# Optimization experiments

Measured on AMD Instinct MI355X. Metric: run time of the kernel, lower is better.

The kernel has to match this reference:

```python
"""YOCO-style hybrid decoder trunk: gated DeltaNet layers, then differential-attention layers sharing one K/V.

Layers [0, DEPTH//2) use gated DeltaNet linear attention (chunked). Each has a combined q/k/v/z/beta/alpha
projection, a causal depthwise conv on q/k/v, L2-normalised q/k, per-head decay and a gated per-head RMSNorm.
The residual stream after the last DeltaNet layer (including its MLP) is projected once to a shared K/V.
Layers [DEPTH//2, DEPTH) use causal NoPE differential attention on that K/V, each with its own query
projection, lambda and sub-LN. Every layer ends with a squared-ReLU MLP. Each sub-layer is post-normalised:
x <- LayerNorm(alpha*x + f(x)).

Input x: (BATCH, SEQ, D_MODEL) float32. Output: (BATCH, SEQ, D_MODEL).
"""
import math
import jax, jax.numpy as jnp
from jax import lax

D_MODEL = 2048
BATCH = 8
SEQ = 4096
DEPTH = 4

N_A_LAYERS = DEPTH // 2
N_B_LAYERS = DEPTH - N_A_LAYERS
GDN_HEADS = 16
GDN_DK = 128
GDN_DV = 128
GDN_QK_WIDTH = GDN_HEADS * GDN_DK
GDN_V_WIDTH = GDN_HEADS * GDN_DV
GDN_CONV_CH = 2 * GDN_QK_WIDTH + GDN_V_WIDTH
GDN_PROJ = GDN_CONV_CH + GDN_V_WIDTH + 2 * GDN_HEADS
CONV_WIDTH = 4
CHUNK = 64
GDN_EPS = 1e-6
DIFF_HEADS = 16
DIFF_DK = D_MODEL // DIFF_HEADS // 2
DIFF_DV = 2 * DIFF_DK
DIFF_Q_WIDTH = 2 * DIFF_HEADS * DIFF_DK
DIFF_V_WIDTH = DIFF_HEADS * DIFF_DV
Q_BLOCK = 128
SUBLN_EPS = 1e-5
D_FF = 4 * D_MODEL
ALPHA = (2 * DEPTH) ** 0.25
BETA = (8 * DEPTH) ** -0.25
LN_EPS = 1e-5


def layer_norm(x, g, b):
    xf = x.astype(jnp.float32)
    mu = jnp.mean(xf, axis=-1, keepdims=True)
    var = jnp.mean(jnp.square(xf - mu), axis=-1, keepdims=True)
    return ((xf - mu) * lax.rsqrt(var + LN_EPS) * g + b).astype(x.dtype)


def rms_norm(x, w, eps):
    xf = x.astype(jnp.float32)
    return (xf * lax.rsqrt(jnp.mean(jnp.square(xf), axis=-1, keepdims=True) + eps) * w).astype(x.dtype)


def l2_normalize(x):
    xf = x.astype(jnp.float32)
    return xf * lax.rsqrt(jnp.sum(jnp.square(xf), axis=-1, keepdims=True) + GDN_EPS)


def causal_conv_silu(u, w):
    S = u.shape[1]
    K = w.shape[0]
    up = jnp.pad(u, ((0, 0), (K - 1, 0), (0, 0)))
    y = up[:, 0:S] * w[0]
    for j in range(1, K):
        y = y + up[:, j:j + S] * w[j]
    return jax.nn.silu(y)


def gated_delta_rule_chunked(q, k, v, g, beta):
    """q,k: [B,H,S,dk] (unit-norm k, scaled q); v: [B,H,S,dv]; g (log decay), beta: [B,H,S].
    Recurrence S_t = exp(g_t) S_{t-1} (I - beta_t k_t k_t^T) + beta_t k_t v_t^T, o_t = S_t^T q_t."""
    B, H, S, dk = q.shape
    dv = v.shape[-1]
    N = S // CHUNK
    q = q.reshape(B, H, N, CHUNK, dk)
    k = k.reshape(B, H, N, CHUNK, dk)
    v = v.reshape(B, H, N, CHUNK, dv)
    beta = beta.reshape(B, H, N, CHUNK)
    g = jnp.cumsum(g.reshape(B, H, N, CHUNK), axis=-1)
    causal = jnp.tril(jnp.ones((CHUNK, CHUNK), dtype=bool))
    strict = jnp.tril(jnp.ones((CHUNK, CHUNK), dtype=bool), k=-1)
    decay = jnp.exp(jnp.where(causal, g[..., :, None] - g[..., None, :], -jnp.inf))
    k_beta = k * beta[..., None]
    lower = jnp.where(strict, jnp.einsum('bhnid,bhnjd->bhnij', k_beta, k) * decay, 0.0)
    tri = lower + jnp.eye(CHUNK, dtype=lower.dtype)
    rhs = jnp.concatenate([v * beta[..., None], k_beta * jnp.exp(g)[..., None]], axis=-1)
    sol = lax.linalg.triangular_solve(tri, rhs, left_side=True, lower=True, unit_diagonal=True)
    u, w = sol[..., :dv], sol[..., dv:]
    attn_intra = jnp.einsum('bhnid,bhnjd->bhnij', q, k) * decay

    def step(state, inp):
        q_n, k_n, u_n, w_n, g_n, a_n = inp
        v_new = u_n - jnp.einsum('bhck,bhkv->bhcv', w_n, state)
        o = (jnp.einsum('bhck,bhkv->bhcv', q_n * jnp.exp(g_n)[..., None], state)
             + jnp.einsum('bhij,bhjv->bhiv', a_n, v_new))
        g_last = g_n[..., -1]
        state = (state * jnp.exp(g_last)[..., None, None]
                 + jnp.einsum('bhck,bhcv->bhkv', k_n * jnp.exp(g_last[..., None] - g_n)[..., None], v_new))
        return state, o

    to_front = lambda t: jnp.moveaxis(t, 2, 0)
    xs = (to_front(q), to_front(k), to_front(u), to_front(w), to_front(g), to_front(attn_intra))
    state0 = jnp.zeros((B, H, dk, dv), jnp.float32)
    _, o = lax.scan(step, state0, xs)
    return jnp.moveaxis(o, 0, 2).reshape(B, H, S, dv)


def gated_deltanet(x, w_in, conv_w, a_log, dt_bias, norm_w, w_out):
    B, S, _ = x.shape
    p = x @ w_in
    qkv = causal_conv_silu(p[..., :GDN_CONV_CH], conv_w)
    z = p[..., GDN_CONV_CH:GDN_CONV_CH + GDN_V_WIDTH]
    b = p[..., GDN_CONV_CH + GDN_V_WIDTH:GDN_CONV_CH + GDN_V_WIDTH + GDN_HEADS]
    a = p[..., GDN_CONV_CH + GDN_V_WIDTH + GDN_HEADS:]
    q = l2_normalize(qkv[..., :GDN_QK_WIDTH].reshape(B, S, GDN_HEADS, GDN_DK)) * (GDN_DK ** -0.5)
    k = l2_normalize(qkv[..., GDN_QK_WIDTH:2 * GDN_QK_WIDTH].reshape(B, S, GDN_HEADS, GDN_DK))
    v = qkv[..., 2 * GDN_QK_WIDTH:].reshape(B, S, GDN_HEADS, GDN_DV).astype(jnp.float32)
    beta = jax.nn.sigmoid(b.astype(jnp.float32))
    g = -jnp.exp(a_log.astype(jnp.float32)) * jax.nn.softplus(a.astype(jnp.float32) + dt_bias.astype(jnp.float32))
    tr = lambda t: jnp.swapaxes(t, 1, 2)
    o = gated_delta_rule_chunked(tr(q), tr(k), tr(v), tr(g), tr(beta))
    o = jnp.swapaxes(o, 1, 2).astype(x.dtype)
    o = rms_norm(o, norm_w, GDN_EPS) * jax.nn.silu(z.reshape(B, S, GDN_HEADS, GDN_DV))
    return o.reshape(B, S, GDN_V_WIDTH) @ w_out


def shared_kv(x, w_kv):
    B, S, _ = x.shape
    kv = x @ w_kv
    k = kv[..., :DIFF_Q_WIDTH].reshape(B, S, DIFF_HEADS, 2, DIFF_DK).transpose(0, 2, 3, 1, 4)
    v = kv[..., DIFF_Q_WIDTH:].reshape(B, S, DIFF_HEADS, DIFF_DV).transpose(0, 2, 1, 3)
    return k, v


def diff_attention(x, w_q, lam_params, subln_w, w_o, k_sh, v_sh, lambda_init):
    B, S, _ = x.shape
    nb = S // Q_BLOCK
    q = (x @ w_q).reshape(B, S, DIFF_HEADS, 2, DIFF_DK).transpose(0, 2, 3, 1, 4)
    qb = q.reshape(B, DIFF_HEADS, 2, nb, Q_BLOCK, DIFF_DK).transpose(3, 0, 1, 2, 4, 5)
    lp = lam_params.astype(jnp.float32)
    lam = jnp.exp(jnp.sum(lp[0] * lp[1])) - jnp.exp(jnp.sum(lp[2] * lp[3])) + lambda_init
    k_pos = jnp.arange(S)
    scale = DIFF_DK ** -0.5

    def block(args):
        q_i, i = args
        s = jnp.einsum('bhcqd,bhckd->bhcqk', q_i, k_sh).astype(jnp.float32) * scale
        q_pos = i * Q_BLOCK + jnp.arange(Q_BLOCK)
        s = jnp.where(k_pos[None, :] <= q_pos[:, None], s, -jnp.inf)
        p = jax.nn.softmax(s, axis=-1)
        attn = p[:, :, 0] - lam * p[:, :, 1]
        return jnp.einsum('bhqk,bhkv->bhqv', attn.astype(v_sh.dtype), v_sh)

    o = lax.map(block, (qb, jnp.arange(nb)))
    o = o.transpose(1, 2, 0, 3, 4).reshape(B, DIFF_HEADS, S, DIFF_DV)
    o = rms_norm(o, subln_w, SUBLN_EPS) * (1.0 - lambda_init)
    return o.transpose(0, 2, 1, 3).reshape(B, S, DIFF_V_WIDTH) @ w_o


def sq_relu_mlp(x, w_up, w_down):
    return jnp.square(jax.nn.relu(x @ w_up)) @ w_down


def setup_inputs(seed: int = 0) -> dict:
    key = jax.random.key(seed)
    ks = jax.random.split(key, 16)
    nrm = lambda k, shape, scale: jax.random.normal(k, shape, jnp.float32) * scale
    x = nrm(ks[0], (BATCH, SEQ, D_MODEL), 1.0)
    gdn_w_in = nrm(ks[1], (N_A_LAYERS, D_MODEL, GDN_PROJ), D_MODEL ** -0.5)
    gdn_conv_w = nrm(ks[2], (N_A_LAYERS, CONV_WIDTH, GDN_CONV_CH), CONV_WIDTH ** -0.5)
    gdn_a_log = jnp.log(jax.random.uniform(ks[3], (N_A_LAYERS, GDN_HEADS), jnp.float32, 1.0, 16.0))
    dt = jnp.exp(jax.random.uniform(ks[4], (N_A_LAYERS, GDN_HEADS), jnp.float32, math.log(1e-3), math.log(1e-1)))
    gdn_dt_bias = dt + jnp.log(-jnp.expm1(-dt))
    gdn_norm_w = 1.0 + nrm(ks[5], (N_A_LAYERS, GDN_DV), 0.02)
    gdn_w_out = nrm(ks[6], (N_A_LAYERS, GDN_V_WIDTH, D_MODEL), GDN_V_WIDTH ** -0.5 * BETA)
    diff_w_q = nrm(ks[7], (N_B_LAYERS, D_MODEL, DIFF_Q_WIDTH), D_MODEL ** -0.5)
    diff_lambda = nrm(ks[8], (N_B_LAYERS, 4, DIFF_DK), 0.1)
    diff_subln_w = 1.0 + nrm(ks[9], (N_B_LAYERS, DIFF_DV), 0.02)
    diff_w_o = nrm(ks[10], (N_B_LAYERS, DIFF_V_WIDTH, D_MODEL), DIFF_V_WIDTH ** -0.5 * BETA)
    shared_w_kv = nrm(ks[11], (D_MODEL, DIFF_Q_WIDTH + DIFF_V_WIDTH), D_MODEL ** -0.5)
    mlp_w_up = nrm(ks[12], (DEPTH, D_MODEL, D_FF), D_MODEL ** -0.5)
    mlp_w_down = nrm(ks[13], (DEPTH, D_FF, D_MODEL), D_FF ** -0.5 * BETA)
    ln_g = 1.0 + nrm(ks[14], (DEPTH, 2, D_MODEL), 0.02)
    ln_b = nrm(ks[15], (DEPTH, 2, D_MODEL), 0.02)
    return {"x": x, "gdn_w_in": gdn_w_in, "gdn_conv_w": gdn_conv_w, "gdn_a_log": gdn_a_log,
            "gdn_dt_bias": gdn_dt_bias, "gdn_norm_w": gdn_norm_w, "gdn_w_out": gdn_w_out,
            "diff_w_q": diff_w_q, "diff_lambda": diff_lambda, "diff_subln_w": diff_subln_w,
            "diff_w_o": diff_w_o, "shared_w_kv": shared_w_kv, "mlp_w_up": mlp_w_up,
            "mlp_w_down": mlp_w_down, "ln_g": ln_g, "ln_b": ln_b}


def reference(x, gdn_w_in, gdn_conv_w, gdn_a_log, gdn_dt_bias, gdn_norm_w, gdn_w_out,
              diff_w_q, diff_lambda, diff_subln_w, diff_w_o, shared_w_kv, mlp_w_up,
              mlp_w_down, ln_g, ln_b):
    k_sh = None
    v_sh = None
    for l in range(DEPTH):
        if l < N_A_LAYERS:
            h = gated_deltanet(x, gdn_w_in[l], gdn_conv_w[l], gdn_a_log[l], gdn_dt_bias[l],
                               gdn_norm_w[l], gdn_w_out[l])
        else:
            j = l - N_A_LAYERS
            lambda_init = 0.8 - 0.6 * math.exp(-0.3 * l)
            h = diff_attention(x, diff_w_q[j], diff_lambda[j], diff_subln_w[j], diff_w_o[j],
                               k_sh, v_sh, lambda_init)
        x = layer_norm(ALPHA * x + h, ln_g[l, 0], ln_b[l, 0])
        x = layer_norm(ALPHA * x + sq_relu_mlp(x, mlp_w_up[l], mlp_w_down[l]), ln_g[l, 1], ln_b[l, 1])
        if l == N_A_LAYERS - 1:
            k_sh, v_sh = shared_kv(x, shared_w_kv)
    return x
```

## Files before the change

kernel.hip:

```cpp
#include <hip/hip_runtime.h>
#include <hip/hip_bf16.h>
#include <cstdio>
#include <cstdint>
#include <cmath>

namespace pg8 {
#define PG8_LAS __attribute__((address_space(3)))
typedef unsigned short bf16_t;
typedef short bf16x8 __attribute__((ext_vector_type(8)));
typedef float f32x4 __attribute__((ext_vector_type(4)));
typedef unsigned u32x4 __attribute__((ext_vector_type(4)));
constexpr int BM = 256, BK = 64, HALF = 128, HTB = HALF * BK * 2  , STAGE_BYTES = 8 * HTB, NXCD = 8, WGM = 8;

__host__ __device__ __forceinline__ int lds_byte(int r, int c) { const int st = (r >> 4) * 2 + (c >> 5), rr = r & 15, cc = c & 31, ob = rr * 64 + cc * 2; return st * 1024 + (ob ^ (((ob >> 9) & 1) << 5)); }
__host__ __device__ __forceinline__ void stage_rc(int b, int& R, int& C) { const int st = b / 1024, sb = b % 1024, swz = sb ^ (((sb >> 9) & 1) << 5); R = (st >> 1) * 16 + swz / 64; C = (st & 1) * 32 + (swz % 64) / 2; }
__host__ __device__ __forceinline__ int perm32(int rho) { const int n = rho >> 4, i = rho & 15; return 8 * (i >> 2) + 4 * n + (i & 3); }

struct Unit { int pm, pn; };
struct Gemm { const bf16_t* A; const bf16_t* Bt; int M, N, K, lda; };

struct StaticOrder {
    int nM, nN, nwg, G, c;
    __host__ __device__ void init(int M, int N, int G_, int c_) { nM = M / BM; nN = N / BM; nwg = nM * nN; G = G_; c = c_; }
    __host__ __device__ bool next(int i, Unit& u) const {
// ... 333 lines not shown
    SBAR(); \
    GAPB(o[0]=__builtin_amdgcn_mfma_f32_32x32x16_bf16(PAF(0),VFR(0),o[0],0,0,0), C0,0); \
    GAPB(o[1]=__builtin_amdgcn_mfma_f32_32x32x16_bf16(PAF(0),VFR(4),o[1],0,0,0), C0,4); \
    KRD(GL,0); GAPB(o[0]=__builtin_amdgcn_mfma_f32_32x32x16_bf16(PAF(1),VFR(1),o[0],0,0,0), C0,8); \
    KRD(GL,1); GAPB(o[1]=__builtin_amdgcn_mfma_f32_32x32x16_bf16(PAF(1),VFR(5),o[1],0,0,0), C0,12); \
    KRD(GL,2); GAPB(o[0]=__builtin_amdgcn_mfma_f32_32x32x16_bf16(PAF(2),VFR(2),o[0],0,0,0), C1,0); \
    KRD(GL,3); GAPB(o[1]=__builtin_amdgcn_mfma_f32_32x32x16_bf16(PAF(2),VFR(6),o[1],0,0,0), C1,4); \
    GAPB(o[0]=__builtin_amdgcn_mfma_f32_32x32x16_bf16(PAF(3),VFR(3),o[0],0,0,0), C1,8); \
    GAPB(o[1]=__builtin_amdgcn_mfma_f32_32x32x16_bf16(PAF(3),VFR(7),o[1],0,0,0), C1,12); \
    }while(0)
  int t=1;
  #undef CMASK
  #define CMASK(P0,P1,t) do{}while(0)
  for(;t+5<NT;t+=2){
    STEP(pB0,pB1,pA0,pA1,t,true,true,true);     WAIT_BAR(2); RESC(); ROT();
    STEP(pA0,pA1,pB0,pB1,t+1,true,true,true);   WAIT_BAR(2); RESC(); ROT();
  }
  #undef CMASK
  #define CMASK(P0,P1,t) do{int jb_=(t)-(NT-4); if(jb_>=0)cmask(P0,P1,jb_,qrel,hi);}while(0)
  #define ENDW(tt) do{ if((tt)+3<NT){WAIT_BAR(2);} else if((tt)+2<NT){WAIT_BAR(1);} else {WAIT_BAR(0);} }while(0)
  for(;t+1<NT;t+=2){
    STEP(pB0,pB1,pA0,pA1,t,(t+3<NT),(t+1<NT),(t+1<NT));       ENDW(t);   RESC(); ROT();
    STEP(pA0,pA1,pB0,pB1,t+1,(t+4<NT),(t+2<NT),(t+2<NT));     ENDW(t+1); RESC(); ROT();
  }
  STEP(pB0,pB1,pA0,pA1,NT-1,false,false,false); RESC();
  { float sacc=pB0[0]+pB0[1]; _Pragma("unroll") for(int r=2;r<16;++r)sacc+=pB0[r]; _Pragma("unroll") for(int r=0;r<16;++r)sacc+=pB1[r]; l_reg+=sacc;
    pw0=(u32x4){PKW(pB0,0),PKW(pB0,2),PKW(pB0,4),PKW(pB0,6)};pw1=(u32x4){PKW(pB0,8),PKW(pB0,10),PKW(pB0,12),PKW(pB0,14)};pw2=(u32x4){PKW(pB1,0),PKW(pB1,2),PKW(pB1,4),PKW(pB1,6)};pw3=(u32x4){PKW(pB1,8),PKW(pB1,10),PKW(pB1,12),PKW(pB1,14)};
    SBAR(); pv(o,vb0+sl_cur,PAF(0),PAF(1),PAF(2),PAF(3)); }
  #undef PKW
  #undef PAF
  #undef VFR
  #undef PIN
  #undef MX3
  #undef GAPA
  #undef GAPB
  #undef EX
  #undef VRD
  #undef KRD
  #undef STEP
  #undef ENDW
  {auto rr=__builtin_amdgcn_permlane32_swap(__float_as_uint(l_reg),__float_as_uint(l_reg),false,false);l_reg=__uint_as_float(rr[0])+__uint_as_float(rr[1]);}
  if(hi==0)wsf[32+r32]=l_reg;asm volatile("s_waitcnt lgkmcnt(0)":::"memory");
  float rli[16];
  #pragma unroll
  for(int r=0;r<16;++r)rli[r]=__builtin_amdgcn_rcpf(wsf[32+crow(r,hi)]);
  bf16*Ow=O+(rowbase+q0+wid*QBLK)*DM+ocol;
  { bf16*stg=(bf16*)(shm+LDS_OST)+wid*2048;
    #pragma unroll
    for(int r=0;r<16;++r){const int orow=crow(r,hi);
      #pragma unroll
      for(int d0=0;d0<2;++d0)stg[orow*64+d0*32+r32]=__float2bfloat16(o[d0][r]*rli[r]);}
    asm volatile("s_waitcnt lgkmcnt(0)":::"memory");
    #pragma unroll
    for(int i=0;i<4;++i){const int row=i*8+(lane>>3),ch=lane&7; const u32x4 v=*(const u32x4*)(stg+row*64+ch*8); ATTN_STORE16(Ow+(long)row*DM+ch*8,v);} }
  asm volatile("s_waitcnt lgkmcnt(0)\n\ts_barrier":::"memory");
  #undef DMA_K
  #undef DMA_V
  #undef CMASK
  #undef START
  #undef RESC
  #undef ROT
}
constexpr int ATTN_LDS_BYTES=LDS_BYTES;
struct AttnTensors { const bf16* Q; const bf16* K; const bf16* V; bf16* O0; bf16* O1; };
struct AttnUnit { int b, h, c, e, qb; };
struct StaticOrder {
  int vcu, G;
  __device__ __forceinline__ explicit StaticOrder(int grid,int block):vcu((grid%8==0)?(block%8)*(grid/8)+block/8:block),G(grid){}
  __device__ __forceinline__ bool next(int i,AttnUnit&u)const{ const int per=32; const int trip=vcu+(i/per)*G; if(trip>=BATCH*16*2)return false; const int j=i%per;
    u.b=trip>>5; u.h=(trip>>1)&15; u.c=trip&1; u.e=j>>4; u.qb=15-(j&15); return true; }
  __device__ __forceinline__ void a_ready(const AttnUnit&)const{}
  __device__ __forceinline__ void done(const AttnUnit&)const{}
};
template<class Sched,int THRL=8> __device__ __forceinline__ void attn_phase(char*lds,const AttnTensors&T,const Sched&S){
  AttnUnit u;
  for(int i=0;S.next(i,u);++i){ S.a_ready(u); attn_unit<THRL>(u.b,u.h*128+u.c*64,u.h*128+u.e*64,u.h*128+u.e*64,u.qb,T.Q,T.K,T.V,u.c?T.O1:T.O0,lds); S.done(u); }
}
#undef SBAR
#undef WAIT_BAR
}

constexpr int NWAVES = 8;
#ifndef MK_PER_PHASE
#define MK_PER_PHASE 1
#endif

constexpr int BATCH = 8, SEQ = 4096, DMODEL = 2048, MROWS = BATCH * SEQ, DFF = 8192, NHEADS = 16, HD = 128;
constexpr int GDN_PROJ = 8224, GDN_MAIN = 8192, CONVC = 6144, NCG = MROWS / 64;
constexpr float ALPHA_RES = 1.6817928305074292f;
constexpr float LN_EPS = 1e-5f, GDN_EPS = 1e-6f, SUBLN_EPS = 1e-5f;
constexpr int N_PHASES = 39;

constexpr size_t MiB = 1u << 20;
constexpr size_t WS_CTL = 0, CTL_ZERO_BYTES = 1 * MiB;
constexpr size_t WS_ONES = 1 * MiB, WS_ZEROS = WS_ONES + 8192, WS_MU = WS_ONES + 65536, WS_RSTD = WS_MU + 131072;
constexpr size_t WS_BETA = 2 * MiB, WS_G = 4 * MiB;
constexpr size_t WS_HALO = 9 * MiB;
constexpr size_t WS_WA = 27 * MiB, WS_WB = 60 * MiB;
constexpr size_t WS_ATTN = 27 * MiB;
constexpr size_t WS_XB = 92 * MiB;
constexpr size_t WS_Y = 220 * MiB;
constexpr size_t WS_R1 = 476 * MiB;
constexpr size_t WS_END = 988 * MiB;
constexpr size_t QTR = 128 * MiB;
constexpr int CW_TMO = 0;
constexpr int CW_BAR = 4096;

constexpr int RING_OFF = 0, RING_BYTES = 131072;
constexpr int LDSCTL_OFF = RING_BYTES, MISC_OFF = LDSCTL_OFF + 320;
constexpr int LDS_BYTES = 147456;
static_assert(MISC_OFF + 128 <= LDS_BYTES, "LDS map");

#define GAS __attribute__((address_space(1)))
#define LAS __attribute__((address_space(3)))
typedef unsigned short bf16;
typedef unsigned v4u __attribute__((ext_vector_type(4)));
typedef unsigned v2u __attribute__((ext_vector_type(2)));
typedef float f32x4 __attribute__((ext_vector_type(4)));
typedef float f32x16 __attribute__((ext_vector_type(16)));
typedef short bf16x8 __attribute__((ext_vector_type(8)));
typedef GAS unsigned gu32;
typedef GAS unsigned long long gu64;
#define RLX_AGENT __ATOMIC_RELAXED, __HIP_MEMORY_SCOPE_AGENT
#define LDS_WAIT() asm volatile("s_waitcnt lgkmcnt(0)" ::: "memory")
#define VM_WAIT() asm volatile("s_waitcnt vmcnt(0)" ::: "memory")
#define WG_BAR() asm volatile("s_waitcnt lgkmcnt(0)\n\ts_barrier" ::: "memory")
__device__ __forceinline__ unsigned f2bf(float f) { unsigned u = __builtin_bit_cast(unsigned, f); return (u + 0x7fffu + ((u >> 16) & 1u)) >> 16; }
__device__ __forceinline__ unsigned pk2(float lo, float hi) { return f2bf(lo) | (f2bf(hi) << 16); }
__device__ __forceinline__ float bflo(unsigned w) { return __builtin_bit_cast(float, w << 16); }
__device__ __forceinline__ float bfhi(unsigned w) { return __builtin_bit_cast(float, w & 0xffff0000u); }
__device__ __forceinline__ float bf2f(bf16 h) { return __builtin_bit_cast(float, (unsigned)h << 16); }
__device__ __forceinline__ float fast_exp(float x) { return __builtin_amdgcn_exp2f(x * 1.4426950408889634f); }
__device__ __forceinline__ float silu_f(float x) { return x * __builtin_amdgcn_rcpf(1.f + __expf(-x)); }

#define XB_TMO      128
#define XB_XCNT(j)  (256  + 64 * (j))
#define XB_XSUB(j)  (1280 + 64 * (j))
#define XB_XGEN(j)  (2304 + 64 * (j))
#define XB_TOP      3328
#define XB_TOPGEN   3392
#define XCD_BAR_WORDS 3456
#define XB_SPIN_CAP (1u << 18)

__device__ __forceinline__ unsigned xb_ld(unsigned* p)              { return __hip_atomic_load(p, __ATOMIC_RELAXED, __HIP_MEMORY_SCOPE_AGENT); }
__device__ __forceinline__ unsigned xb_add(unsigned* p, unsigned v) { return __hip_atomic_fetch_add(p, v, __ATOMIC_RELAXED, __HIP_MEMORY_SCOPE_AGENT); }
__device__ __forceinline__ unsigned xb_xcc_id() { return (unsigned)__builtin_amdgcn_s_getreg((3 << 11) | 20) & 0xFu; }
#define XB_SPIN(cond, bar) do { unsigned _sp = 0; while (cond) { __builtin_amdgcn_s_sleep(1); \
    if ((++_sp & 255u) == 0u) { if (xb_ld(&(bar)[XB_TMO])) break; if (_sp > XB_SPIN_CAP) { atomicAdd(&(bar)[XB_TMO], 1u); break; } } } } while (0)

struct XcdBarrier {
    unsigned* bar; unsigned x;
    volatile LAS unsigned* st;
};
__device__ __forceinline__ XcdBarrier xcd_barrier_post(unsigned* bar, volatile LAS unsigned* st) {
    XcdBarrier b; b.bar = bar; b.x = xb_xcc_id(); b.st = st;
    if (threadIdx.x == 0) (void)xb_add(&bar[XB_XCNT(b.x)], 1u);
    return b;
}
__device__ __forceinline__ void xcd_barrier_complete(unsigned* bar, unsigned x, unsigned& nloc, unsigned& nx) {
    const unsigned G = gridDim.x * gridDim.y * gridDim.z;
    unsigned sum, cnt, mine, sp = 0u;
    for (;;) {
        sum = 0u; cnt = 0u; mine = 0u;
#pragma unroll
        for (unsigned j = 0; j < 16; ++j) { const unsigned c = xb_ld(&bar[XB_XCNT(j)]); sum += c; cnt += (c > 0u) ? 1u : 0u; mine = (j == x) ? c : mine; }
        if (sum == G) break;
        __builtin_amdgcn_s_sleep(1);
// ... 319 lines not shown
            for (int c = 0; c < 8; ++c) s += d[c] * d[c];
            s = sum16(s); const float rs = post * __builtin_amdgcn_rsqf(s * (1.f / HD) + SUBLN_EPS);
            const f32x4 wa = *(const f32x4*)(subln_w + (col & 127)), wb = *(const f32x4*)(subln_w + (col & 127) + 4);
#pragma unroll
            for (int c = 0; c < 8; ++c) d[c] = d[c] * rs * (c < 4 ? wa[c] : wb[c - 4]);
            v4u w; w.x = pk2(d[0], d[1]); w.y = pk2(d[2], d[3]); w.z = pk2(d[4], d[5]); w.w = pk2(d[6], d[7]); *(v4u*)(og + off) = w; }
    }
}
#ifndef PG8_SP2
#define PG8_SP2 true
#endif
#ifndef PG8_ALIGN
#define PG8_ALIGN true
#endif
#ifndef EN_P0
#define EN_P0 1
#endif
#ifndef EN_G1
#define EN_G1 1
#endif
#ifndef EN_G2
#define EN_G2 1
#endif
#ifndef EN_G3
#define EN_G3 1
#endif
#ifndef EN_G4
#define EN_G4 1
#endif
#ifndef EN_G5
#define EN_G5 1
#endif
#ifndef EN_G6
#define EN_G6 1
#endif
#ifndef EN_G7
#define EN_G7 1
#endif
#ifndef EN_G8
#define EN_G8 1
#endif
#ifndef EN_G9
#define EN_G9 1
#endif
#ifndef EN_D1
#define EN_D1 1
#endif
#ifndef EN_D2
#define EN_D2 1
#endif
#ifndef EN_D3
#define EN_D3 1
#endif
#ifndef EN_D4
#define EN_D4 1
#endif
#ifndef EN_D5
#define EN_D5 1
#endif
#ifndef EN_D6U
#define EN_D6U 1
#endif
#ifndef EN_D6D
#define EN_D6D 1
#endif
#ifndef EN_D7
#define EN_D7 1
#endif
struct Args { const float* in[16]; float* out; unsigned char* ws; int ph_lo, ph_hi; };
__global__ void __launch_bounds__(NWAVES * 64, 2) yoco_fwd(Args args) {
    extern __shared__ __attribute__((aligned(16))) unsigned char lds_raw[];
    LAS unsigned char* lds = (LAS unsigned char*)lds_raw;
    volatile LAS unsigned* MISC = (volatile LAS unsigned*)(lds + MISC_OFF);
    const int tid = threadIdx.x, lane = tid & 63, wave = __builtin_amdgcn_readfirstlane(tid >> 6);
    const int G = gridDim.x, bx = blockIdx.x, vcu = (G % 8 == 0) ? (bx % 8) * (G / 8) + bx / 8 : bx;
    const int gw = vcu * NWAVES + wave, NGW = G * NWAVES, gtid = vcu * NWAVES * 64 + tid, NGT = G * NWAVES * 64;
    const float* ln_g = args.in[14]; const float* ln_b = args.in[15];
    for (int u = tid; u < (LDS_BYTES - LDSCTL_OFF) / 4; u += NWAVES * 64) ((LAS unsigned*)(lds + LDSCTL_OFF))[u] = 0u;
    __syncthreads();
    XcdBarrier bar; bar.bar = (unsigned*)(args.ws + WS_CTL) + CW_BAR; bar.x = 0; bar.st = nullptr;
    if (!MK_PER_PHASE) bar = xcd_barrier_post((unsigned*)(args.ws + WS_CTL) + CW_BAR, MISC + 8);
    const int lo = args.ph_lo, hi = args.ph_hi;
#define IN(k) (lo <= (k) && (k) < hi)
#define FRESH_LANE() int ln_ = lane; asm volatile("" : "+v"(ln_)); unsigned char* ws_ = args.ws; asm volatile("" : "+s"(ws_))
#define x_in         (args.in[0])
#define gdn_w_in     (args.in[1])
#define gdn_conv_w   (args.in[2])
#define gdn_a_log    (args.in[3])
#define gdn_dt_bias  (args.in[4])
#define gdn_norm_w   (args.in[5])
#define gdn_w_out    (args.in[6])
#define diff_w_q     (args.in[7])
#define diff_lambda  (args.in[8])
#define diff_subln_w (args.in[9])
#define diff_w_o     (args.in[10])
#define shared_w_kv  (args.in[11])
#define mlp_w_up     (args.in[12])
#define mlp_w_down   (args.in[13])
#define ones  ((float*)(ws_ + WS_ONES))
#define zeros ((float*)(ws_ + WS_ZEROS))
#define mu    ((float*)(ws_ + WS_MU))
#define rstd  ((float*)(ws_ + WS_RSTD))
#define beta  ((float*)(ws_ + WS_BETA))
#define gdec  ((float*)(ws_ + WS_G))
#define halo  ((bf16*)(ws_ + WS_HALO))
#define WA    ((bf16*)(ws_ + WS_WA))
#define WB    ((bf16*)(ws_ + WS_WB))
#define attnb ((bf16*)(ws_ + WS_ATTN))
#define XB    ((bf16*)(ws_ + WS_XB))
#define Y     ((float*)(ws_ + WS_Y))
#define R1    ((bf16*)(ws_ + WS_R1))
#define Kb    (R1)
#define Vb    (R1 + QTR / 2)
#define Qb    (R1 + 2 * (QTR / 2))
#define O0    (R1 + 3 * (QTR / 2))
#define O1    (XB)
#define HID   (Qb)
#define SEAM(k) do { if (!MK_PER_PHASE && (k) + 1 < hi) xcd_barrier(bar); } while (0)

    if (EN_P0 && IN(0)) { FRESH_LANE();
        for (int i = gtid; i < DMODEL; i += NGT) { ones[i] = 1.f; zeros[i] = 0.f; }
        for (int i = gtid; i < MROWS; i += NGT) { mu[i] = 0.f; rstd[i] = 1.f; }
        for (int m = gw; m < MROWS; m += NGW) row_to_bf16(x_in + (size_t)m * DMODEL, XB + (size_t)m * DMODEL, ln_);
        convert_w(lds, gw, NGW, wave, ln_, gdn_w_in, DMODEL, GDN_PROJ, 0, GDN_PROJ, WA, 0);
        SEAM(0);
    }
    for (int l = 0; l < 2; ++l) {
        const int pb = 1 + 9 * l;
        if (EN_G1 && IN(pb + 0)) { FRESH_LANE();
            pg8::Gemm g{XB, WA, MROWS, GDN_MAIN, DMODEL, DMODEL}; pg8::StaticOrder S; S.init(MROWS, GDN_MAIN, G, bx);
            pg8::EpiStore<0> E{R1, GDN_MAIN, 0, 0, -1, 1.f, halo};
            pg8::gemm_phase<pg8::EpiStore<0>, pg8::StaticOrder, PG8_ALIGN, PG8_SP2>(lds + RING_OFF, g, S, E);
            ba_proj(XB, WA, gdn_a_log + l * 16, gdn_dt_bias + l * 16, beta, gdec, gw, NGW, ln_);
            SEAM(pb + 0);
        }
        if (EN_G2 && IN(pb + 1)) { FRESH_LANE(); gdn_chunk_phase(lds, R1, halo, beta, gdec, XB, attnb, gdn_conv_w + (size_t)l * 4 * CONVC, vcu, G); SEAM(pb + 1); }
        if (EN_G3 && IN(pb + 2)) { FRESH_LANE(); gdn_scan_phase(lds, R1, XB, attnb, gdec, vcu, G); SEAM(pb + 2); }
        if (EN_G4 && IN(pb + 3)) { FRESH_LANE();
            gdn_gate_phase(R1, gdn_norm_w + l * HD, gw, NGW, ln_);
            convert_w(lds, gw, NGW, wave, ln_, gdn_w_out + (size_t)l * DMODEL * DMODEL, DMODEL, DMODEL, 0, DMODEL, WA, 0);
            convert_w(lds, gw, NGW, wave, ln_, mlp_w_up + (size_t)l * DMODEL * DFF, DMODEL, DFF, 0, DFF, WB, 0);
            SEAM(pb + 3);
        }
        if (EN_G5 && IN(pb + 4)) { FRESH_LANE();
            pg8::Gemm g{R1 + 4096, WA, MROWS, DMODEL, DMODEL, GDN_MAIN}; pg8::StaticOrder S; S.init(MROWS, DMODEL, G, bx);
            const float* yin = (l == 0) ? x_in : Y; const float* xg = (l == 0) ? ones : ln_g + (size_t)((l - 1) * 2 + 1) * DMODEL; const float* xbt = (l == 0) ? zeros : ln_b + (size_t)((l - 1) * 2 + 1) * DMODEL;
            pg8::EpiResid E{yin, Y, mu, rstd, xg, xbt, DMODEL, ALPHA_RES};
            pg8::gemm_phase<pg8::EpiResid, pg8::StaticOrder, PG8_ALIGN, PG8_SP2>(lds + RING_OFF, g, S, E);
            SEAM(pb + 4);
        }
        const float* g1 = ln_g + (size_t)(l * 2) * DMODEL; const float* b1 = ln_b + (size_t)(l * 2) * DMODEL;
        if (EN_G6 && IN(pb + 5)) { FRESH_LANE();
            for (int m = gw; m < MROWS; m += NGW) ln_row(Y + (size_t)m * DMODEL, g1, b1, mu + m, rstd + m, XB + (size_t)m * DMODEL, nullptr, ln_);
            convert_w(lds, gw, NGW, wave, ln_, mlp_w_down + (size_t)l * DFF * DMODEL, DFF, DMODEL, 0, DMODEL, WA, 0);
            SEAM(pb + 5);
        }
        if (EN_G7 && IN(pb + 6)) { FRESH_LANE();
            pg8::Gemm g{XB, WB, MROWS, DFF, DMODEL, DMODEL}; pg8::StaticOrder S; S.init(MROWS, DFF, G, bx);
            pg8::EpiStore<1> E{R1, DFF, 0, 0, -1, 1.f, nullptr};
            pg8::gemm_phase<pg8::EpiStore<1>, pg8::StaticOrder, PG8_ALIGN, PG8_SP2>(lds + RING_OFF, g, S, E);
            SEAM(pb + 6);
        }
        if (EN_G8 && IN(pb + 7)) { FRESH_LANE();
            pg8::Gemm g{R1, WA, MROWS, DMODEL, DFF, DFF}; pg8::StaticOrder S; S.init(MROWS, DMODEL, G, bx);
            pg8::EpiResid E{Y, Y, mu, rstd, g1, b1, DMODEL, ALPHA_RES};
            pg8::gemm_phase<pg8::EpiResid, pg8::StaticOrder, PG8_ALIGN, PG8_SP2>(lds + RING_OFF, g, S, E);
            SEAM(pb + 7);
        }
        if (EN_G9 && IN(pb + 8)) { FRESH_LANE();
            const float* g2 = ln_g + (size_t)(l * 2 + 1) * DMODEL; const float* b2 = ln_b + (size_t)(l * 2 + 1) * DMODEL;
            for (int m = gw; m < MROWS; m += NGW) ln_row(Y + (size_t)m * DMODEL, g2, b2, mu + m, rstd + m, XB + (size_t)m * DMODEL, nullptr, ln_);
            if (l == 0) convert_w(lds, gw, NGW, wave, ln_, gdn_w_in + (size_t)DMODEL * GDN_PROJ, DMODEL, GDN_PROJ, 0, GDN_PROJ, WA, 0);
            else { convert_w(lds, gw, NGW, wave, ln_, shared_w_kv, DMODEL, 2 * DMODEL, 0, 2 * DMODEL, WA, 0);
                   convert_w(lds, gw, NGW, wave, ln_, diff_w_q, DMODEL, DMODEL, 0, DMODEL, WA, 2 * DMODEL); }
            SEAM(pb + 8);
        }
    }
    for (int j = 0; j < 2; ++j) {
        const int pb = 19 + 10 * j, L = 2 + j;
        const float* xg = ln_g + (size_t)((L - 1) * 2 + 1) * DMODEL; const float* xbt = ln_b + (size_t)((L - 1) * 2 + 1) * DMODEL;
        if (EN_D1 && IN(pb + 0)) { FRESH_LANE();
            const int N = (j == 0) ? 3 * DMODEL : DMODEL;
            pg8::Gemm g{XB, WA, MROWS, N, DMODEL, DMODEL}; pg8::StaticOrder S; S.init(MROWS, N, G, bx);
            pg8::EpiStore<0> E{(j == 0) ? Kb : Qb, DMODEL, (j == 0) ? DMODEL : 0, QTR / 2, (j == 0) ? 2 : 0, attn_body::C2, nullptr};
            pg8::gemm_phase<pg8::EpiStore<0>, pg8::StaticOrder, PG8_ALIGN, PG8_SP2>(lds + RING_OFF, g, S, E);
            SEAM(pb + 0);
        }
        if (EN_D2 && IN(pb + 1)) { FRESH_LANE();
            const attn_body::AttnTensors AT{(const attn_body::bf16*)Qb, (const attn_body::bf16*)Kb, (const attn_body::bf16*)Vb, (attn_body::bf16*)O0, (attn_body::bf16*)O1};
            const attn_body::StaticOrder S(G, bx);
            attn_body::attn_phase<attn_body::StaticOrder>((char*)lds_raw + RING_OFF, AT, S);
            SEAM(pb + 1);
        }
        if (EN_D3 && IN(pb + 2)) { FRESH_LANE();
            const float lambda_init = 0.8f - 0.6f * expf(-0.3f * (float)L);
            diff_combine_phase(O0, O1, Qb, diff_lambda + (size_t)j * 256, diff_subln_w + j * HD, lambda_init, gw, NGW, ln_);
            convert_w(lds, gw, NGW, wave, ln_, diff_w_o + (size_t)j * DMODEL * DMODEL, DMODEL, DMODEL, 0, DMODEL, WB, 0);
            convert_w(lds, gw, NGW, wave, ln_, mlp_w_up + (size_t)L * DMODEL * DFF, DMODEL, DFF, 0, DFF, WA, 0);
            SEAM(pb + 2);
        }
        if (EN_D4 && IN(pb + 3)) { FRESH_LANE();
            pg8::Gemm g{Qb, WB, MROWS, DMODEL, DMODEL, DMODEL}; pg8::StaticOrder S; S.init(MROWS, DMODEL, G, bx);
            pg8::EpiResid E{Y, Y, mu, rstd, xg, xbt, DMODEL, ALPHA_RES};
            pg8::gemm_phase<pg8::EpiResid, pg8::StaticOrder, PG8_ALIGN, PG8_SP2>(lds + RING_OFF, g, S, E);
            SEAM(pb + 3);
        }
        const float* g1 = ln_g + (size_t)(L * 2) * DMODEL; const float* b1 = ln_b + (size_t)(L * 2) * DMODEL;
        if (EN_D5 && IN(pb + 4)) { FRESH_LANE();
            for (int m = gw; m < MROWS; m += NGW) ln_row(Y + (size_t)m * DMODEL, g1, b1, mu + m, rstd + m, XB + (size_t)m * DMODEL, nullptr, ln_);
            convert_w(lds, gw, NGW, wave, ln_, mlp_w_down + (size_t)L * DFF * DMODEL, DFF, DMODEL, 0, DMODEL, WB, 0);
            SEAM(pb + 4);
        }
        for (int hf = 0; hf < 2; ++hf) {
            const size_t roff = (size_t)hf * (MROWS / 2);
            if (EN_D6U && IN(pb + 5 + 2 * hf)) { FRESH_LANE();
                pg8::Gemm g{XB + roff * DMODEL, WA, MROWS / 2, DFF, DMODEL, DMODEL}; pg8::StaticOrder S; S.init(MROWS / 2, DFF, G, bx);
                pg8::EpiStore<1> E{HID, DFF, 0, 0, -1, 1.f, nullptr};
                pg8::gemm_phase<pg8::EpiStore<1>, pg8::StaticOrder, PG8_ALIGN, PG8_SP2>(lds + RING_OFF, g, S, E);
                SEAM(pb + 5 + 2 * hf);
            }
            if (EN_D6D && IN(pb + 6 + 2 * hf)) { FRESH_LANE();
                pg8::Gemm g{HID, WB, MROWS / 2, DMODEL, DFF, DFF}; pg8::StaticOrder S; S.init(MROWS / 2, DMODEL, G, bx);
                pg8::EpiResid E{Y + roff * DMODEL, Y + roff * DMODEL, mu + roff, rstd + roff, g1, b1, DMODEL, ALPHA_RES};
                pg8::gemm_phase<pg8::EpiResid, pg8::StaticOrder, PG8_ALIGN, PG8_SP2>(lds + RING_OFF, g, S, E);
                SEAM(pb + 6 + 2 * hf);
            }
        }
        if (EN_D7 && IN(pb + 9)) { FRESH_LANE();
            const float* g2 = ln_g + (size_t)(L * 2 + 1) * DMODEL; const float* b2 = ln_b + (size_t)(L * 2 + 1) * DMODEL;
            if (j == 0) { for (int m = gw; m < MROWS; m += NGW) ln_row(Y + (size_t)m * DMODEL, g2, b2, mu + m, rstd + m, XB + (size_t)m * DMODEL, nullptr, ln_);
                          convert_w(lds, gw, NGW, wave, ln_, diff_w_q + (size_t)DMODEL * DMODEL, DMODEL, DMODEL, 0, DMODEL, WA, 0); }
            else { for (int m = gw; m < MROWS; m += NGW) ln_row(Y + (size_t)m * DMODEL, g2, b2, mu + m, rstd + m, nullptr, args.out + (size_t)m * DMODEL, ln_); }
            SEAM(pb + 9);
        }
    }
#undef IN
#undef SEAM
}

extern "C" void kernel_launch(void* const* d_in, const int* in_sizes, int n_in, void* d_out, int out_size, void* d_ws, size_t ws_size, hipStream_t stream) {
    static int grid = 0;
    if (grid == 0) {
        if (n_in != 16 || in_sizes[0] != MROWS * DMODEL || out_size != MROWS * DMODEL || ws_size < WS_END) { fprintf(stderr, "kernel_launch: unexpected shapes / workspace (n_in %d, ws %zu < %zu); nothing launched\n", n_in, ws_size, (size_t)WS_END); grid = -1; return; }
        int dev = 0, cus = 0, per_cu = 0;
        if (hipGetDevice(&dev) != hipSuccess || hipDeviceGetAttribute(&cus, hipDeviceAttributeMultiprocessorCount, dev) != hipSuccess) { grid = -1; return; }
        if (hipFuncSetAttribute((const void*)yoco_fwd, hipFuncAttributeMaxDynamicSharedMemorySize, LDS_BYTES) != hipSuccess) { fprintf(stderr, "kernel_launch: hipFuncSetAttribute failed\n"); grid = -1; return; }
        if (hipOccupancyMaxActiveBlocksPerMultiprocessor(&per_cu, (const void*)yoco_fwd, NWAVES * 64, LDS_BYTES) != hipSuccess || per_cu < 1)
            fprintf(stderr, "kernel_launch: note: occupancy query reports %d workgroups per CU\n", per_cu);
        (void)hipGetLastError();
        grid = cus;
    }
    if (grid < 0) return;
    if (hipMemsetAsync((char*)d_ws + WS_CTL, 0, CTL_ZERO_BYTES, stream) != hipSuccess) return;
    Args a{};
    for (int i = 0; i < 16; ++i) a.in[i] = (const float*)d_in[i];
    a.out = (float*)d_out; a.ws = (unsigned char*)d_ws;
#if MK_PER_PHASE
    for (int k = 0; k < N_PHASES; ++k) { a.ph_lo = k; a.ph_hi = k + 1; hipLaunchKernelGGL(yoco_fwd, dim3(grid), dim3(NWAVES * 64), LDS_BYTES, stream, a); }
#else
    a.ph_lo = 0; a.ph_hi = N_PHASES;
    hipLaunchKernelGGL(yoco_fwd, dim3(grid), dim3(NWAVES * 64), LDS_BYTES, stream, a);
#endif
    const hipError_t le = hipPeekAtLastError();
    if (le != hipSuccess) fprintf(stderr, "kernel_launch: launch failed: %s\n", hipGetErrorName(le));
}
```

Before: 18.28 ms.

## Run all phases in one persistent launch with grid barriers between phases

Sets MK_PER_PHASE to 0, so the whole forward pass runs in a single persistent kernel and phases are separated by device-wide XCD barriers instead of separate per-phase launches. FRESH_LANE now also pins gw, vcu and bx in scalar registers through asm volatile, and every phase uses these copies. This keeps the compiler from rematerialising them or holding them across the large fused body. The aim is to remove per-phase launch overhead and tail gaps. The cost is barrier spin time, and register pressure in one huge kernel could hurt occupancy or code quality.

```diff
diff --git a/kernel.hip b/kernel.hip
--- a/kernel.hip
+++ b/kernel.hip
@@ -439,7 +439,7 @@
 
 constexpr int NWAVES = 8;
 #ifndef MK_PER_PHASE
-#define MK_PER_PHASE 1
+#define MK_PER_PHASE 0
 #endif
 
 constexpr int BATCH = 8, SEQ = 4096, DMODEL = 2048, MROWS = BATCH * SEQ, DFF = 8192, NHEADS = 16, HD = 128;
@@ -925,7 +925,7 @@
     if (!MK_PER_PHASE) bar = xcd_barrier_post((unsigned*)(args.ws + WS_CTL) + CW_BAR, MISC + 8);
     const int lo = args.ph_lo, hi = args.ph_hi;
 #define IN(k) (lo <= (k) && (k) < hi)
-#define FRESH_LANE() int ln_ = lane; asm volatile("" : "+v"(ln_)); unsigned char* ws_ = args.ws; asm volatile("" : "+s"(ws_))
+#define FRESH_LANE() int ln_ = lane; asm volatile("" : "+v"(ln_)); unsigned char* ws_ = args.ws; asm volatile("" : "+s"(ws_)); int gw_ = gw, vcu_ = vcu, bx_ = bx; asm volatile("" : "+s"(gw_), "+s"(vcu_), "+s"(bx_))
 #define x_in         (args.in[0])
 #define gdn_w_in     (args.in[1])
 #define gdn_conv_w   (args.in[2])
@@ -964,29 +964,29 @@
     if (EN_P0 && IN(0)) { FRESH_LANE();
         for (int i = gtid; i < DMODEL; i += NGT) { ones[i] = 1.f; zeros[i] = 0.f; }
         for (int i = gtid; i < MROWS; i += NGT) { mu[i] = 0.f; rstd[i] = 1.f; }
-        for (int m = gw; m < MROWS; m += NGW) row_to_bf16(x_in + (size_t)m * DMODEL, XB + (size_t)m * DMODEL, ln_);
-        convert_w(lds, gw, NGW, wave, ln_, gdn_w_in, DMODEL, GDN_PROJ, 0, GDN_PROJ, WA, 0);
+        for (int m = gw_; m < MROWS; m += NGW) row_to_bf16(x_in + (size_t)m * DMODEL, XB + (size_t)m * DMODEL, ln_);
+        convert_w(lds, gw_, NGW, wave, ln_, gdn_w_in, DMODEL, GDN_PROJ, 0, GDN_PROJ, WA, 0);
         SEAM(0);
     }
     for (int l = 0; l < 2; ++l) {
         const int pb = 1 + 9 * l;
         if (EN_G1 && IN(pb + 0)) { FRESH_LANE();
-            pg8::Gemm g{XB, WA, MROWS, GDN_MAIN, DMODEL, DMODEL}; pg8::StaticOrder S; S.init(MROWS, GDN_MAIN, G, bx);
+            pg8::Gemm g{XB, WA, MROWS, GDN_MAIN, DMODEL, DMODEL}; pg8::StaticOrder S; S.init(MROWS, GDN_MAIN, G, bx_);
             pg8::EpiStore<0> E{R1, GDN_MAIN, 0, 0, -1, 1.f, halo};
             pg8::gemm_phase<pg8::EpiStore<0>, pg8::StaticOrder, PG8_ALIGN, PG8_SP2>(lds + RING_OFF, g, S, E);
-            ba_proj(XB, WA, gdn_a_log + l * 16, gdn_dt_bias + l * 16, beta, gdec, gw, NGW, ln_);
+            ba_proj(XB, WA, gdn_a_log + l * 16, gdn_dt_bias + l * 16, beta, gdec, gw_, NGW, ln_);
             SEAM(pb + 0);
         }
-        if (EN_G2 && IN(pb + 1)) { FRESH_LANE(); gdn_chunk_phase(lds, R1, halo, beta, gdec, XB, attnb, gdn_conv_w + (size_t)l * 4 * CONVC, vcu, G); SEAM(pb + 1); }
-        if (EN_G3 && IN(pb + 2)) { FRESH_LANE(); gdn_scan_phase(lds, R1, XB, attnb, gdec, vcu, G); SEAM(pb + 2); }
+        if (EN_G2 && IN(pb + 1)) { FRESH_LANE(); gdn_chunk_phase(lds, R1, halo, beta, gdec, XB, attnb, gdn_conv_w + (size_t)l * 4 * CONVC, vcu_, G); SEAM(pb + 1); }
+        if (EN_G3 && IN(pb + 2)) { FRESH_LANE(); gdn_scan_phase(lds, R1, XB, attnb, gdec, vcu_, G); SEAM(pb + 2); }
         if (EN_G4 && IN(pb + 3)) { FRESH_LANE();
-            gdn_gate_phase(R1, gdn_norm_w + l * HD, gw, NGW, ln_);
-            convert_w(lds, gw, NGW, wave, ln_, gdn_w_out + (size_t)l * DMODEL * DMODEL, DMODEL, DMODEL, 0, DMODEL, WA, 0);
-            convert_w(lds, gw, NGW, wave, ln_, mlp_w_up + (size_t)l * DMODEL * DFF, DMODEL, DFF, 0, DFF, WB, 0);
+            gdn_gate_phase(R1, gdn_norm_w + l * HD, gw_, NGW, ln_);
+            convert_w(lds, gw_, NGW, wave, ln_, gdn_w_out + (size_t)l * DMODEL * DMODEL, DMODEL, DMODEL, 0, DMODEL, WA, 0);
+            convert_w(lds, gw_, NGW, wave, ln_, mlp_w_up + (size_t)l * DMODEL * DFF, DMODEL, DFF, 0, DFF, WB, 0);
             SEAM(pb + 3);
         }
         if (EN_G5 && IN(pb + 4)) { FRESH_LANE();
-            pg8::Gemm g{R1 + 4096, WA, MROWS, DMODEL, DMODEL, GDN_MAIN}; pg8::StaticOrder S; S.init(MROWS, DMODEL, G, bx);
+            pg8::Gemm g{R1 + 4096, WA, MROWS, DMODEL, DMODEL, GDN_MAIN}; pg8::StaticOrder S; S.init(MROWS, DMODEL, G, bx_);
             const float* yin = (l == 0) ? x_in : Y; const float* xg = (l == 0) ? ones : ln_g + (size_t)((l - 1) * 2 + 1) * DMODEL; const float* xbt = (l == 0) ? zeros : ln_b + (size_t)((l - 1) * 2 + 1) * DMODEL;
             pg8::EpiResid E{yin, Y, mu, rstd, xg, xbt, DMODEL, ALPHA_RES};
             pg8::gemm_phase<pg8::EpiResid, pg8::StaticOrder, PG8_ALIGN, PG8_SP2>(lds + RING_OFF, g, S, E);
@@ -994,28 +994,28 @@
         }
         const float* g1 = ln_g + (size_t)(l * 2) * DMODEL; const float* b1 = ln_b + (size_t)(l * 2) * DMODEL;
         if (EN_G6 && IN(pb + 5)) { FRESH_LANE();
-            for (int m = gw; m < MROWS; m += NGW) ln_row(Y + (size_t)m * DMODEL, g1, b1, mu + m, rstd + m, XB + (size_t)m * DMODEL, nullptr, ln_);
-            convert_w(lds, gw, NGW, wave, ln_, mlp_w_down + (size_t)l * DFF * DMODEL, DFF, DMODEL, 0, DMODEL, WA, 0);
+            for (int m = gw_; m < MROWS; m += NGW) ln_row(Y + (size_t)m * DMODEL, g1, b1, mu + m, rstd + m, XB + (size_t)m * DMODEL, nullptr, ln_);
+            convert_w(lds, gw_, NGW, wave, ln_, mlp_w_down + (size_t)l * DFF * DMODEL, DFF, DMODEL, 0, DMODEL, WA, 0);
             SEAM(pb + 5);
         }
         if (EN_G7 && IN(pb + 6)) { FRESH_LANE();
-            pg8::Gemm g{XB, WB, MROWS, DFF, DMODEL, DMODEL}; pg8::StaticOrder S; S.init(MROWS, DFF, G, bx);
+            pg8::Gemm g{XB, WB, MROWS, DFF, DMODEL, DMODEL}; pg8::StaticOrder S; S.init(MROWS, DFF, G, bx_);
             pg8::EpiStore<1> E{R1, DFF, 0, 0, -1, 1.f, nullptr};
             pg8::gemm_phase<pg8::EpiStore<1>, pg8::StaticOrder, PG8_ALIGN, PG8_SP2>(lds + RING_OFF, g, S, E);
             SEAM(pb + 6);
         }
         if (EN_G8 && IN(pb + 7)) { FRESH_LANE();
-            pg8::Gemm g{R1, WA, MROWS, DMODEL, DFF, DFF}; pg8::StaticOrder S; S.init(MROWS, DMODEL, G, bx);
+            pg8::Gemm g{R1, WA, MROWS, DMODEL, DFF, DFF}; pg8::StaticOrder S; S.init(MROWS, DMODEL, G, bx_);
             pg8::EpiResid E{Y, Y, mu, rstd, g1, b1, DMODEL, ALPHA_RES};
             pg8::gemm_phase<pg8::EpiResid, pg8::StaticOrder, PG8_ALIGN, PG8_SP2>(lds + RING_OFF, g, S, E);
             SEAM(pb + 7);
         }
         if (EN_G9 && IN(pb + 8)) { FRESH_LANE();
             const float* g2 = ln_g + (size_t)(l * 2 + 1) * DMODEL; const float* b2 = ln_b + (size_t)(l * 2 + 1) * DMODEL;
-            for (int m = gw; m < MROWS; m += NGW) ln_row(Y + (size_t)m * DMODEL, g2, b2, mu + m, rstd + m, XB + (size_t)m * DMODEL, nullptr, ln_);
-            if (l == 0) convert_w(lds, gw, NGW, wave, ln_, gdn_w_in + (size_t)DMODEL * GDN_PROJ, DMODEL, GDN_PROJ, 0, GDN_PROJ, WA, 0);
-            else { convert_w(lds, gw, NGW, wave, ln_, shared_w_kv, DMODEL, 2 * DMODEL, 0, 2 * DMODEL, WA, 0);
-                   convert_w(lds, gw, NGW, wave, ln_, diff_w_q, DMODEL, DMODEL, 0, DMODEL, WA, 2 * DMODEL); }
+            for (int m = gw_; m < MROWS; m += NGW) ln_row(Y + (size_t)m * DMODEL, g2, b2, mu + m, rstd + m, XB + (size_t)m * DMODEL, nullptr, ln_);
+            if (l == 0) convert_w(lds, gw_, NGW, wave, ln_, gdn_w_in + (size_t)DMODEL * GDN_PROJ, DMODEL, GDN_PROJ, 0, GDN_PROJ, WA, 0);
+            else { convert_w(lds, gw_, NGW, wave, ln_, shared_w_kv, DMODEL, 2 * DMODEL, 0, 2 * DMODEL, WA, 0);
+                   convert_w(lds, gw_, NGW, wave, ln_, diff_w_q, DMODEL, DMODEL, 0, DMODEL, WA, 2 * DMODEL); }
             SEAM(pb + 8);
         }
     }
@@ -1024,46 +1024,46 @@
         const float* xg = ln_g + (size_t)((L - 1) * 2 + 1) * DMODEL; const float* xbt = ln_b + (size_t)((L - 1) * 2 + 1) * DMODEL;
         if (EN_D1 && IN(pb + 0)) { FRESH_LANE();
             const int N = (j == 0) ? 3 * DMODEL : DMODEL;
-            pg8::Gemm g{XB, WA, MROWS, N, DMODEL, DMODEL}; pg8::StaticOrder S; S.init(MROWS, N, G, bx);
+            pg8::Gemm g{XB, WA, MROWS, N, DMODEL, DMODEL}; pg8::StaticOrder S; S.init(MROWS, N, G, bx_);
             pg8::EpiStore<0> E{(j == 0) ? Kb : Qb, DMODEL, (j == 0) ? DMODEL : 0, QTR / 2, (j == 0) ? 2 : 0, attn_body::C2, nullptr};
             pg8::gemm_phase<pg8::EpiStore<0>, pg8::StaticOrder, PG8_ALIGN, PG8_SP2>(lds + RING_OFF, g, S, E);
             SEAM(pb + 0);
         }
         if (EN_D2 && IN(pb + 1)) { FRESH_LANE();
             const attn_body::AttnTensors AT{(const attn_body::bf16*)Qb, (const attn_body::bf16*)Kb, (const attn_body::bf16*)Vb, (attn_body::bf16*)O0, (attn_body::bf16*)O1};
-            const attn_body::StaticOrder S(G, bx);
+            const attn_body::StaticOrder S(G, bx_);
             attn_body::attn_phase<attn_body::StaticOrder>((char*)lds_raw + RING_OFF, AT, S);
             SEAM(pb + 1);
         }
         if (EN_D3 && IN(pb + 2)) { FRESH_LANE();
             const float lambda_init = 0.8f - 0.6f * expf(-0.3f * (float)L);
-            diff_combine_phase(O0, O1, Qb, diff_lambda + (size_t)j * 256, diff_subln_w + j * HD, lambda_init, gw, NGW, ln_);
-            convert_w(lds, gw, NGW, wave, ln_, diff_w_o + (size_t)j * DMODEL * DMODEL, DMODEL, DMODEL, 0, DMODEL, WB, 0);
-            convert_w(lds, gw, NGW, wave, ln_, mlp_w_up + (size_t)L * DMODEL * DFF, DMODEL, DFF, 0, DFF, WA, 0);
+            diff_combine_phase(O0, O1, Qb, diff_lambda + (size_t)j * 256, diff_subln_w + j * HD, lambda_init, gw_, NGW, ln_);
+            convert_w(lds, gw_, NGW, wave, ln_, diff_w_o + (size_t)j * DMODEL * DMODEL, DMODEL, DMODEL, 0, DMODEL, WB, 0);
+            convert_w(lds, gw_, NGW, wave, ln_, mlp_w_up + (size_t)L * DMODEL * DFF, DMODEL, DFF, 0, DFF, WA, 0);
             SEAM(pb + 2);
         }
         if (EN_D4 && IN(pb + 3)) { FRESH_LANE();
-            pg8::Gemm g{Qb, WB, MROWS, DMODEL, DMODEL, DMODEL}; pg8::StaticOrder S; S.init(MROWS, DMODEL, G, bx);
+            pg8::Gemm g{Qb, WB, MROWS, DMODEL, DMODEL, DMODEL}; pg8::StaticOrder S; S.init(MROWS, DMODEL, G, bx_);
             pg8::EpiResid E{Y, Y, mu, rstd, xg, xbt, DMODEL, ALPHA_RES};
             pg8::gemm_phase<pg8::EpiResid, pg8::StaticOrder, PG8_ALIGN, PG8_SP2>(lds + RING_OFF, g, S, E);
             SEAM(pb + 3);
         }
         const float* g1 = ln_g + (size_t)(L * 2) * DMODEL; const float* b1 = ln_b + (size_t)(L * 2) * DMODEL;
         if (EN_D5 && IN(pb + 4)) { FRESH_LANE();
-            for (int m = gw; m < MROWS; m += NGW) ln_row(Y + (size_t)m * DMODEL, g1, b1, mu + m, rstd + m, XB + (size_t)m * DMODEL, nullptr, ln_);
-            convert_w(lds, gw, NGW, wave, ln_, mlp_w_down + (size_t)L * DFF * DMODEL, DFF, DMODEL, 0, DMODEL, WB, 0);
+            for (int m = gw_; m < MROWS; m += NGW) ln_row(Y + (size_t)m * DMODEL, g1, b1, mu + m, rstd + m, XB + (size_t)m * DMODEL, nullptr, ln_);
+            convert_w(lds, gw_, NGW, wave, ln_, mlp_w_down + (size_t)L * DFF * DMODEL, DFF, DMODEL, 0, DMODEL, WB, 0);
             SEAM(pb + 4);
         }
         for (int hf = 0; hf < 2; ++hf) {
             const size_t roff = (size_t)hf * (MROWS / 2);
             if (EN_D6U && IN(pb + 5 + 2 * hf)) { FRESH_LANE();
-                pg8::Gemm g{XB + roff * DMODEL, WA, MROWS / 2, DFF, DMODEL, DMODEL}; pg8::StaticOrder S; S.init(MROWS / 2, DFF, G, bx);
+                pg8::Gemm g{XB + roff * DMODEL, WA, MROWS / 2, DFF, DMODEL, DMODEL}; pg8::StaticOrder S; S.init(MROWS / 2, DFF, G, bx_);
                 pg8::EpiStore<1> E{HID, DFF, 0, 0, -1, 1.f, nullptr};
                 pg8::gemm_phase<pg8::EpiStore<1>, pg8::StaticOrder, PG8_ALIGN, PG8_SP2>(lds + RING_OFF, g, S, E);
                 SEAM(pb + 5 + 2 * hf);
             }
             if (EN_D6D && IN(pb + 6 + 2 * hf)) { FRESH_LANE();
-                pg8::Gemm g{HID, WB, MROWS / 2, DMODEL, DFF, DFF}; pg8::StaticOrder S; S.init(MROWS / 2, DMODEL, G, bx);
+                pg8::Gemm g{HID, WB, MROWS / 2, DMODEL, DFF, DFF}; pg8::StaticOrder S; S.init(MROWS / 2, DMODEL, G, bx_);
                 pg8::EpiResid E{Y + roff * DMODEL, Y + roff * DMODEL, mu + roff, rstd + roff, g1, b1, DMODEL, ALPHA_RES};
                 pg8::gemm_phase<pg8::EpiResid, pg8::StaticOrder, PG8_ALIGN, PG8_SP2>(lds + RING_OFF, g, S, E);
                 SEAM(pb + 6 + 2 * hf);
@@ -1071,9 +1071,9 @@
         }
         if (EN_D7 && IN(pb + 9)) { FRESH_LANE();
             const float* g2 = ln_g + (size_t)(L * 2 + 1) * DMODEL; const float* b2 = ln_b + (size_t)(L * 2 + 1) * DMODEL;
-            if (j == 0) { for (int m = gw; m < MROWS; m += NGW) ln_row(Y + (size_t)m * DMODEL, g2, b2, mu + m, rstd + m, XB + (size_t)m * DMODEL, nullptr, ln_);
-                          convert_w(lds, gw, NGW, wave, ln_, diff_w_q + (size_t)DMODEL * DMODEL, DMODEL, DMODEL, 0, DMODEL, WA, 0); }
-            else { for (int m = gw; m < MROWS; m += NGW) ln_row(Y + (size_t)m * DMODEL, g2, b2, mu + m, rstd + m, nullptr, args.out + (size_t)m * DMODEL, ln_); }
+            if (j == 0) { for (int m = gw_; m < MROWS; m += NGW) ln_row(Y + (size_t)m * DMODEL, g2, b2, mu + m, rstd + m, XB + (size_t)m * DMODEL, nullptr, ln_);
+                          convert_w(lds, gw_, NGW, wave, ln_, diff_w_q + (size_t)DMODEL * DMODEL, DMODEL, DMODEL, 0, DMODEL, WA, 0); }
+            else { for (int m = gw_; m < MROWS; m += NGW) ln_row(Y + (size_t)m * DMODEL, g2, b2, mu + m, rstd + m, nullptr, args.out + (size_t)m * DMODEL, ln_); }
             SEAM(pb + 9);
         }
     }
```

After: 18.26 ms. Within noise of the previous version (-0.1%).
